# Optimization experiments

Measured on AMD Instinct MI355X. Metric: run time of the kernel, lower is better.

## Reference

```python
"""Hybrid bidirectional encoder block (one macaron layer + final RMSNorm).

Per layer (pre-RMSNorm everywhere, plain residual adds):
  x = x + 1/2 * SwiGLU_1(RMSNorm(x))
  h = RMSNorm(x); p = h @ W_in  (single combined projection, columns partitioned)
      MLA head group    : q-latent | kv-latent | shared decoupled rotary key
      dilated head group: q | k | v
  x = x + W_out( concat[ RMSNorm_g(MLA(p)), RMSNorm_g(DilatedSWA(p)) ] )
  x = x + 1/2 * SwiGLU_2(RMSNorm(x))
y = RMSNorm(x)

Input  x: (BATCH, SEQ, D_MODEL) float32.  Output: (BATCH, SEQ, D_MODEL).
All per-layer parameters carry a leading DEPTH axis.
"""
import jax, jax.numpy as jnp
from jax import lax
import numpy as np

D_MODEL = 1024
BATCH = 32
SEQ = 2048
DEPTH = 1

D_MIX = D_MODEL
HEAD_DIM = 64
N_MLA_HEADS = D_MIX // 2 // HEAD_DIM
N_DIL_HEADS = D_MIX // 2 // HEAD_DIM
MLA_NOPE_DIM = HEAD_DIM
MLA_ROPE_DIM = HEAD_DIM // 2
MLA_V_DIM = HEAD_DIM
MLA_Q_LORA = 3 * D_MODEL // 8
MLA_KV_LORA = D_MODEL // 4
D_MLA_OUT = N_MLA_HEADS * MLA_V_DIM
D_DIL_OUT = N_DIL_HEADS * HEAD_DIM
D_IN_PROJ = MLA_Q_LORA + MLA_KV_LORA + MLA_ROPE_DIM + 3 * D_DIL_OUT
IN_SPLITS = (MLA_Q_LORA, MLA_Q_LORA + MLA_KV_LORA, MLA_Q_LORA + MLA_KV_LORA + MLA_ROPE_DIM)
DIL_PAIRS = ((128, 1), (512, 4), (2048, 16))
PARTIAL_ROT_DIM = HEAD_DIM // 4
ROPE_THETA = 500000.0
D_FF = ((8 * D_MODEL // 3 + 255) // 256) * 256
Q_BLOCK = 128
NORM_EPS = 1e-6
MASK_VALUE = -1e30


def rms_norm(x, g):
    xf = x.astype(jnp.float32)
    y = xf * lax.rsqrt(jnp.mean(xf * xf, axis=-1, keepdims=True) + NORM_EPS)
    return (y * g.astype(jnp.float32)).astype(x.dtype)


def swiglu(x, w_gate, w_up, w_down):
    return (jax.nn.silu(x @ w_gate) * (x @ w_up)) @ w_down


def rope_tables(seq, rot_dim, dtype):
    half = rot_dim // 2
    inv_freq = ROPE_THETA ** (-jnp.arange(half, dtype=jnp.float32) * (2.0 / rot_dim))
    ang = jnp.arange(seq, dtype=jnp.float32)[:, None] * inv_freq[None, :]
    return jnp.cos(ang).astype(dtype), jnp.sin(ang).astype(dtype)


def apply_rope(x, cos, sin):
    half = cos.shape[-1]
    c = cos[:, None, :]
    s = sin[:, None, :]
    x1 = x[..., :half]
    x2 = x[..., half:2 * half]
    return jnp.concatenate([x1 * c - x2 * s, x2 * c + x1 * s, x[..., 2 * half:]], axis=-1)


def dense_attention(q, k, v):
    b, s, h, dk = q.shape
    nb = s // Q_BLOCK
    scale = dk ** -0.5
    qb = q.reshape(b, nb, Q_BLOCK, h, dk).transpose(1, 0, 2, 3, 4)

    def one_block(qblk):
        sc = jnp.einsum('bqhd,bkhd->bhqk', qblk, k, preferred_element_type=jnp.float32) * scale
        p = jax.nn.softmax(sc, axis=-1)
        return jnp.einsum('bhqk,bkhd->bqhd', p.astype(v.dtype), v)

    out = lax.map(one_block, qb)
    return out.transpose(1, 0, 2, 3, 4).reshape(b, s, h, v.shape[-1])


def banded_attention(q, k, v, half):
    L, dh = q.shape[-2], q.shape[-1]
    lead = q.shape[:-2]
    blk = min(Q_BLOCK, L)
    nb = -(-L // blk)
    lp = nb * blk
    span = blk + 2 * half
    pad_lead = [(0, 0)] * len(lead)
    qp = jnp.pad(q, pad_lead + [(0, lp - L), (0, 0)])
    kp = jnp.pad(k, pad_lead + [(half, lp - L + half), (0, 0)])
    vp = jnp.pad(v, pad_lead + [(half, lp - L + half), (0, 0)])
    idx = np.arange(nb)[:, None] * blk + np.arange(span)[None, :]
    kb = jnp.take(kp, idx, axis=-2)
    vb = jnp.take(vp, idx, axis=-2)
    qb = qp.reshape(*lead, nb, blk, dh)
    sc = jnp.einsum('...nqd,...nkd->...nqk', qb, kb, preferred_element_type=jnp.float32) * (dh ** -0.5)
    key_pos = idx - half
    t = np.arange(span)[None, :]
    qi = np.arange(blk)[:, None]
    band = (t >= qi) & (t <= qi + 2 * half)
    valid = (key_pos >= 0) & (key_pos < L)
    mask = band[None, :, :] & valid[:, None, :]
    sc = jnp.where(mask, sc, MASK_VALUE)
    m = jnp.max(sc, axis=-1, keepdims=True)
    p = jnp.exp(sc - m)
    denom = jnp.sum(p, axis=-1, keepdims=True)
    o = jnp.einsum('...nqk,...nkd->...nqd', (p / denom).astype(v.dtype), vb)
    lse = (m + jnp.log(denom))[..., 0]
    o = o.reshape(*lead, lp, dh)[..., :L, :]
    lse = lse.reshape(*lead, lp)[..., :L]
    return o, lse


def dilated_attention(q, k, v):
    b, s, h, dh = q.shape
    outs, lses = [], []
    for window, dil in DIL_PAIRS:
        L = s // dil

        def strided(t):
            return t.reshape(b, L, dil, h, dh).transpose(0, 2, 3, 1, 4)

        o, lse = banded_attention(strided(q), strided(k), strided(v), window // (2 * dil))
        outs.append(o.transpose(0, 3, 1, 2, 4).reshape(b, s, h, dh))
        lses.append(lse.transpose(0, 3, 1, 2).reshape(b, s, h))
    w = jax.nn.softmax(jnp.stack(lses, axis=0), axis=0)
    return jnp.einsum('nbsh,nbshd->bshd', w.astype(q.dtype), jnp.stack(outs, axis=0))


def _dense(key, fan_in, fan_out):
    return jax.random.normal(key, (DEPTH, fan_in, fan_out), jnp.float32) * fan_in ** -0.5


def _gain(key, dim):
    return 1.0 + 0.02 * jax.random.normal(key, (DEPTH, dim), jnp.float32)


def setup_inputs(seed: int = 0) -> dict:
    key = jax.random.key(seed)
    ks = jax.random.split(key, 20)
    return {
        "x": jax.random.normal(ks[0], (BATCH, SEQ, D_MODEL), jnp.float32),
        "ffn1_norm": _gain(ks[1], D_MODEL),
        "ffn1_w_gate": _dense(ks[2], D_MODEL, D_FF),
        "ffn1_w_up": _dense(ks[3], D_MODEL, D_FF),
        "ffn1_w_down": _dense(ks[4], D_FF, D_MODEL),
        "mix_norm": _gain(ks[5], D_MODEL),
        "w_in": _dense(ks[6], D_MODEL, D_IN_PROJ),
        "mla_q_norm": _gain(ks[7], MLA_Q_LORA),
        "mla_w_uq": _dense(ks[8], MLA_Q_LORA, N_MLA_HEADS * (MLA_NOPE_DIM + MLA_ROPE_DIM)),
        "mla_kv_norm": _gain(ks[9], MLA_KV_LORA),
        "mla_w_ukv": _dense(ks[10], MLA_KV_LORA, N_MLA_HEADS * (MLA_NOPE_DIM + MLA_V_DIM)),
        "mla_out_norm": _gain(ks[11], D_MLA_OUT),
        "dil_out_norm": _gain(ks[12], D_DIL_OUT),
        "w_out": _dense(ks[13], D_MIX, D_MODEL),
        "ffn2_norm": _gain(ks[14], D_MODEL),
        "ffn2_w_gate": _dense(ks[15], D_MODEL, D_FF),
        "ffn2_w_up": _dense(ks[16], D_MODEL, D_FF),
        "ffn2_w_down": _dense(ks[17], D_FF, D_MODEL),
        "final_norm": 1.0 + 0.02 * jax.random.normal(ks[18], (D_MODEL,), jnp.float32),
    }


def reference(x, ffn1_norm, ffn1_w_gate, ffn1_w_up, ffn1_w_down, mix_norm, w_in,
              mla_q_norm, mla_w_uq, mla_kv_norm, mla_w_ukv, mla_out_norm, dil_out_norm,
              w_out, ffn2_norm, ffn2_w_gate, ffn2_w_up, ffn2_w_down, final_norm):
    b, s, _ = x.shape
    cos_p, sin_p = rope_tables(s, PARTIAL_ROT_DIM, x.dtype)
    cos_m, sin_m = rope_tables(s, MLA_ROPE_DIM, x.dtype)
    for l in range(DEPTH):
        x = x + 0.5 * swiglu(rms_norm(x, ffn1_norm[l]), ffn1_w_gate[l], ffn1_w_up[l], ffn1_w_down[l])

        h = rms_norm(x, mix_norm[l])
        proj = h @ w_in[l]
        c_q, c_kv, k_rope, qkv_dil = jnp.split(proj, IN_SPLITS, axis=-1)

        q = (rms_norm(c_q, mla_q_norm[l]) @ mla_w_uq[l]).reshape(b, s, N_MLA_HEADS, MLA_NOPE_DIM + MLA_ROPE_DIM)
        q_mla = jnp.concatenate([q[..., :MLA_NOPE_DIM], apply_rope(q[..., MLA_NOPE_DIM:], cos_m, sin_m)], axis=-1)
        kv = (rms_norm(c_kv, mla_kv_norm[l]) @ mla_w_ukv[l]).reshape(b, s, N_MLA_HEADS, MLA_NOPE_DIM + MLA_V_DIM)
        k_nope = kv[..., :MLA_NOPE_DIM]
        v_mla = kv[..., MLA_NOPE_DIM:]
        k_r = apply_rope(k_rope[:, :, None, :], cos_m, sin_m)
        k_mla = jnp.concatenate([k_nope, jnp.broadcast_to(k_r, (b, s, N_MLA_HEADS, MLA_ROPE_DIM))], axis=-1)
        o_mla = dense_attention(q_mla, k_mla, v_mla).reshape(b, s, D_MLA_OUT)

        qkv = qkv_dil.reshape(b, s, 3, N_DIL_HEADS, HEAD_DIM)
        q_d = apply_rope(qkv[:, :, 0], cos_p, sin_p)
        k_d = apply_rope(qkv[:, :, 1], cos_p, sin_p)
        v_d = qkv[:, :, 2]
        o_dil = dilated_attention(q_d, k_d, v_d).reshape(b, s, D_DIL_OUT)

        mixed = jnp.concatenate([rms_norm(o_mla, mla_out_norm[l]), rms_norm(o_dil, dil_out_norm[l])], axis=-1)
        x = x + mixed @ w_out[l]

        x = x + 0.5 * swiglu(rms_norm(x, ffn2_norm[l]), ffn2_w_gate[l], ffn2_w_up[l], ffn2_w_down[l])
    return rms_norm(x, final_norm)
```

## Files before the change

### kernel.hip

```cpp
#include <hip/hip_runtime.h>
#include <hip/hip_cooperative_groups.h>
#include <cmath>
#include <cstdio>
#include <cstdint>
namespace pg8 {
#define PG8_LAS __attribute__((address_space(3)))
typedef unsigned short bf16_t;
typedef short bf16x8 __attribute__((ext_vector_type(8)));
typedef float f32x4 __attribute__((ext_vector_type(4)));
typedef unsigned u32x4 __attribute__((ext_vector_type(4)));
constexpr int BM = 256, BK = 64, HALF = 128, HTB = HALF * BK * 2  , STAGE_BYTES = 8 * HTB, NXCD = 8, WGM = 8;

__host__ __device__ __forceinline__ int lds_byte(int r, int c) { const int st = (r >> 4) * 2 + (c >> 5), rr = r & 15, cc = c & 31, ob = rr * 64 + cc * 2; return st * 1024 + (ob ^ (((ob >> 9) & 1) << 5)); }
__host__ __device__ __forceinline__ void stage_rc(int b, int& R, int& C) { const int st = b / 1024, sb = b % 1024, swz = sb ^ (((sb >> 9) & 1) << 5); R = (st >> 1) * 16 + swz / 64; C = (st & 1) * 32 + (swz % 64) / 2; }
__host__ __device__ __forceinline__ int perm32(int rho) { const int n = rho >> 4, i = rho & 15; return 8 * (i >> 2) + 4 * n + (i & 3); }

struct Unit { int pm, pn; };
struct Gemm { const bf16_t* A; const bf16_t* Bt; int M, N, K; };

struct StaticOrder {
    int nM, nN, nwg, G, c;
    __host__ __device__ void init(int M, int N, int G_, int c_) { nM = M / BM; nN = N / BM; nwg = nM * nN; G = G_; c = c_; }
    __host__ __device__ bool next(int i, Unit& u) const {
        const long L = (long)i * G + c; if (L >= nwg) return false;
// ... 122 lines not shown
#undef PG8_LDB
#undef PG8_MMA
#undef PG8_WAIT_V
#undef PG8_WAIT_L
#undef PG8_BAR
#undef PG8_SCHED
}
}

namespace cg = cooperative_groups;

#define LAS __attribute__((address_space(3)))
typedef unsigned short bf16_t;
typedef float f32x4 __attribute__((ext_vector_type(4)));
typedef float f32x16 __attribute__((ext_vector_type(16)));
typedef short bf16x8 __attribute__((ext_vector_type(8)));
typedef short s16x4 __attribute__((ext_vector_type(4)));
typedef unsigned u32x2 __attribute__((ext_vector_type(2)));
typedef unsigned u32x4 __attribute__((ext_vector_type(4)));
using pg8::Unit;
typedef float f32x2_t __attribute__((ext_vector_type(2))); typedef __bf16 bf16x2_t __attribute__((ext_vector_type(2)));
__device__ __forceinline__ unsigned cvt_pk_bf16(float lo, float hi) { const f32x2_t v = {lo, hi}; const bf16x2_t b = __builtin_convertvector(v, bf16x2_t); return __builtin_bit_cast(unsigned, b); }

constexpr int NT = 65536, SEQ = 2048, DM = 1024, FF = 2816, NWAVES = 8;
constexpr float EPS = 1e-6f, LOG2E = 1.4426950408889634f;
constexpr float QSCALE_D = 0.125f * LOG2E;
constexpr float QSCALE_M = 0.10206207261596577f * LOG2E;

constexpr size_t MiB = 1u << 20;
constexpr size_t WS_W1GU = 0, WS_W1D = 11 * MiB, WS_W2GU = 17 * MiB, WS_W2D = 28 * MiB, WS_WIN = 34 * MiB, WS_WUQ = 39 * MiB, WS_WUKV = 40 * MiB, WS_WOUT = 41 * MiB;
constexpr size_t WS_ROPE = 43 * MiB;
constexpr size_t WS_SS0 = 44 * MiB, WS_SS1 = 48 * MiB, WS_SS2 = 52 * MiB, WS_SS3 = 56 * MiB, WS_SSQ = 60 * MiB, WS_SSKV = 62 * MiB;
constexpr size_t WS_BAR = 63 * MiB;
constexpr size_t WS_XB = 64 * MiB;
constexpr size_t WS_KVM = WS_XB;
constexpr size_t WS_H = 192 * MiB;
constexpr size_t WS_OD0 = 192 * MiB, WS_OD1 = 256 * MiB, WS_OD2 = 320 * MiB, WS_OMIX = 384 * MiB, WS_LSE = 512 * MiB;
constexpr size_t WS_QD = 544 * MiB, WS_KD = 608 * MiB, WS_VD = 672 * MiB, WS_CQ = 736 * MiB, WS_CKV = 784 * MiB, WS_KR = 816 * MiB, WS_QM = 820 * MiB, WS_END = 916 * MiB;

__device__ __forceinline__ float fast_exp2(float x) { return __builtin_amdgcn_exp2f(x); }
__device__ __forceinline__ float fast_rcp(float x) { return __builtin_amdgcn_rcpf(x); }
__device__ __forceinline__ float bf2f(unsigned short b) { return __uint_as_float((unsigned)b << 16); }
__device__ __forceinline__ float sum4(f32x4 a) { return (a[0] + a[1]) + (a[2] + a[3]); }
__device__ __forceinline__ float sq4(f32x4 a) { return (a[0] * a[0] + a[1] * a[1]) + (a[2] * a[2] + a[3] * a[3]); }
__device__ __forceinline__ float rstd_parts16(const float* ss, int row, float invn) {
    const f32x4* p = (const f32x4*)(ss + (size_t)row * 16);
    const float s = (sum4(p[0]) + sum4(p[1])) + (sum4(p[2]) + sum4(p[3]));
    return rsqrtf(s * invn + EPS);
}

#define EPI_RELANE() int fr, fq; { int t_ = threadIdx.x; asm volatile("" : "+v"(t_)); fr = t_ & 15; fq = (t_ >> 4) & 3; }
struct EpiGateUp {
    static constexpr bool PERM = true, AFTER_DRAIN = false;
    bf16_t* H; const float* ss;
    __device__ __forceinline__ void operator()(const f32x4 (&acc)[2][2][4][2], const Unit& u, int wr, int wc, int fr_in, int fq_in) const {
        EPI_RELANE();
        const int row0 = u.pm * 256 + wr * 64 + fr, col = u.pn * 128 + wc * 32 + 8 * fq;
#pragma unroll
        for (int ai = 0; ai < 2; ++ai)
#pragma unroll
            for (int m = 0; m < 4; ++m) {
                const int row = row0 + ai * 128 + m * 16;
                const float rs = rstd_parts16(ss, row, 1.0f / 1024.0f);
                float o[8];
#pragma unroll
                for (int n = 0; n < 2; ++n)
#pragma unroll
                    for (int j = 0; j < 4; ++j) {
                        const float g = acc[ai][0][m][n][j] * rs, up = acc[ai][1][m][n][j] * rs;
                        o[4 * n + j] = g * fast_rcp(1.0f + fast_exp2(-g * LOG2E)) * up;
                    }
                u32x4 w; w.x = cvt_pk_bf16(o[0], o[1]); w.y = cvt_pk_bf16(o[2], o[3]); w.z = cvt_pk_bf16(o[4], o[5]); w.w = cvt_pk_bf16(o[6], o[7]);
                *(u32x4*)(H + (size_t)row * FF + col) = w;
            }
    }
};
struct EpiResid {
    static constexpr bool PERM = false, AFTER_DRAIN = false;
    bf16_t* xb; float* ss; float alpha;
    __device__ __forceinline__ void operator()(const f32x4 (&acc)[2][2][4][2], const Unit& u, int wr, int wc, int fr_in, int fq_in) const {
        EPI_RELANE();
        const int row0 = u.pm * 256 + wr * 64 + fr, col0 = u.pn * 256 + wc * 32 + 4 * fq;
#pragma unroll
        for (int ai = 0; ai < 2; ++ai)
#pragma unroll
            for (int m = 0; m < 4; ++m) {
                const int row = row0 + ai * 128 + m * 16; float sq = 0.f;
#pragma unroll
                for (int bj = 0; bj < 2; ++bj)
#pragma unroll
                    for (int n = 0; n < 2; ++n) {
                        u32x2* p = (u32x2*)(xb + (size_t)row * DM + col0 + bj * 128 + n * 16);
                        const u32x2 bw = *p;
                        const f32x4 b = {__uint_as_float(bw.x << 16), __uint_as_float(bw.x & 0xffff0000u), __uint_as_float(bw.y << 16), __uint_as_float(bw.y & 0xffff0000u)};
                        const f32x4 v = b + acc[ai][bj][m][n] * alpha; sq += sq4(v);
                        u32x2 w; w.x = cvt_pk_bf16(v[0], v[1]); w.y = cvt_pk_bf16(v[2], v[3]); *p = w;
                    }
                sq += __shfl_xor(sq, 16); sq += __shfl_xor(sq, 32);
                if (fq == 0) ss[(size_t)row * 16 + u.pn * 4 + wc] = sq;
            }
    }
};
struct EpiFinal {
    static constexpr bool PERM = false, AFTER_DRAIN = false;
    const bf16_t* xb; float* X; float* ss; unsigned* cnt; const float* gfin; LAS float* tab;
    __device__ __forceinline__ void operator()(f32x4 (&acc)[2][2][4][2], const Unit& u, int wr, int wc, int fr_in, int fq_in) const {
        EPI_RELANE();
        int tid = threadIdx.x; asm volatile("" : "+v"(tid));
        const int row0 = u.pm * 256 + wr * 64 + fr, col0 = u.pn * 256 + wc * 32 + 4 * fq;
#pragma unroll
        for (int ai = 0; ai < 2; ++ai)
#pragma unroll
            for (int m = 0; m < 4; ++m) {
                const int row = row0 + ai * 128 + m * 16; float sq = 0.f;
#pragma unroll
                for (int bj = 0; bj < 2; ++bj)
#pragma unroll
                    for (int n = 0; n < 2; ++n) {
                        const u32x2 bw = *(const u32x2*)(xb + (size_t)row * DM + col0 + bj * 128 + n * 16);
                        const f32x4 b = {__uint_as_float(bw.x << 16), __uint_as_float(bw.x & 0xffff0000u), __uint_as_float(bw.y << 16), __uint_as_float(bw.y & 0xffff0000u)};
                        const f32x4 v = b + acc[ai][bj][m][n] * 0.5f; acc[ai][bj][m][n] = v; sq += sq4(v);
                    }
                sq += __shfl_xor(sq, 16); sq += __shfl_xor(sq, 32);
                if (fq == 0) ss[(size_t)row * 16 + u.pn * 4 + wc] = sq;
            }
        asm volatile("s_waitcnt vmcnt(0)" ::: "memory");
        __syncthreads();
        if (tid == 0) {
            unsigned* c = cnt + 64 * u.pm;
            __builtin_amdgcn_fence(__ATOMIC_RELEASE, "agent"); asm volatile("s_waitcnt vmcnt(0)" ::: "memory");
            __hip_atomic_fetch_add(c, 1u, __ATOMIC_RELAXED, __HIP_MEMORY_SCOPE_AGENT);
            unsigned sp = 0;
            while (__hip_atomic_load(c, __ATOMIC_RELAXED, __HIP_MEMORY_SCOPE_AGENT) < 4u) { __builtin_amdgcn_s_sleep(2); if (++sp > (1u << 22)) break; }
            __builtin_amdgcn_fence(__ATOMIC_ACQUIRE, "agent"); asm volatile("s_waitcnt vmcnt(0)" ::: "memory");
        }
        __syncthreads();
        if (tid < 256) tab[tid] = rstd_parts16(ss, u.pm * 256 + tid, 1.0f / 1024.0f);
        __syncthreads();
#pragma unroll
        for (int ai = 0; ai < 2; ++ai)
#pragma unroll
            for (int m = 0; m < 4; ++m) {
                const int r = ai * 128 + wr * 64 + m * 16 + fr; const float rs = tab[r];
#pragma unroll
                for (int bj = 0; bj < 2; ++bj)
#pragma unroll
                    for (int n = 0; n < 2; ++n) {
                        const int col = col0 + bj * 128 + n * 16;
                        const f32x4 g = *(const f32x4*)(gfin + col);
                        *(f32x4*)(X + (size_t)(u.pm * 256 + r) * DM + col) = acc[ai][bj][m][n] * rs * g;
                    }
            }
    }
};
struct EpiInProj {
    static constexpr bool PERM = false, AFTER_DRAIN = false;
    const float* ss1; bf16_t *QD, *KD, *VD, *CQ, *CKV, *KR; float *SSQ, *SSKV; const float *cosm, *sinm, *cosp, *sinp;
    __device__ __forceinline__ void operator()(const f32x4 (&acc)[2][2][4][2], const Unit& u, int wr, int wc, int fr_in, int fq_in) const {
        EPI_RELANE();
        const int row0 = u.pm * 256 + wr * 64 + fr, pn = u.pn;
#pragma unroll
        for (int ai = 0; ai < 2; ++ai)
#pragma unroll
            for (int m = 0; m < 4; ++m) {
                const int row = row0 + ai * 128 + m * 16, pos = row & (SEQ - 1);
                const float rs = rstd_parts16(ss1, row, 1.0f / 1024.0f);
                if (pn < 6) {
                    bf16_t* dst = QD + (size_t)(pn >> 1) * ((size_t)NT * 512) + (size_t)row * 512 + (pn & 1) * 256 + wc * 32 + 4 * fq;
                    const float sc = pn < 2 ? rs * QSCALE_D : rs;
                    const bool rope = (pn < 4) && ((wc & 1) == 0);
#pragma unroll
                    for (int bj = 0; bj < 2; ++bj)
#pragma unroll
                        for (int n = 0; n < 2; ++n) {
                            f32x4 v = acc[ai][bj][m][n] * sc;
                            if (n == 0 && rope) {
                                f32x4 pv; pv[0] = __shfl_xor(v[0], 32); pv[1] = __shfl_xor(v[1], 32); pv[2] = __shfl_xor(v[2], 32); pv[3] = __shfl_xor(v[3], 32);
                                const f32x4 c = *(const f32x4*)(cosp + pos * 8 + 4 * (fq & 1)), s = *(const f32x4*)(sinp + pos * 8 + 4 * (fq & 1));
                                v = (fq < 2) ? (v * c - pv * s) : (v * c + pv * s);
                            }
                            u32x2 w; w.x = cvt_pk_bf16(v[0], v[1]); w.y = cvt_pk_bf16(v[2], v[3]);
                            *(u32x2*)(dst + bj * 128 + n * 16) = w;
                        }
                } else if (pn == 6 || pn == 8) {
                    bf16_t* dst = CQ + (pn == 6 ? (size_t)row * 384 : (size_t)NT * 384 + (size_t)row * 256) + wc * 32 + 4 * fq; float sq = 0.f;
#pragma unroll
                    for (int bj = 0; bj < 2; ++bj)
#pragma unroll
                        for (int n = 0; n < 2; ++n) {
                            const f32x4 v = acc[ai][bj][m][n] * rs; sq += sq4(v);
                            u32x2 w; w.x = cvt_pk_bf16(v[0], v[1]); w.y = cvt_pk_bf16(v[2], v[3]);
                            *(u32x2*)(dst + bj * 128 + n * 16) = w;
                        }
                    sq += __shfl_xor(sq, 16); sq += __shfl_xor(sq, 32);
                    if (fq == 0) SSQ[(pn == 6 ? (size_t)row * 8 : (size_t)NT * 8 + (size_t)row * 4) + wc] = sq;
                } else {
                    bf16_t* dst = CQ + (size_t)row * 384 + 256 + wc * 32 + 4 * fq; float sq = 0.f;
#pragma unroll
                    for (int n = 0; n < 2; ++n) {
                        const f32x4 v = acc[ai][0][m][n] * rs; sq += sq4(v);
                        u32x2 w; w.x = cvt_pk_bf16(v[0], v[1]); w.y = cvt_pk_bf16(v[2], v[3]);
                        *(u32x2*)(dst + n * 16) = w;
                    }
                    sq += __shfl_xor(sq, 16); sq += __shfl_xor(sq, 32);
                    if (fq == 0) SSQ[(size_t)row * 8 + 4 + wc] = sq;
                    if (wc == 0) {
                        const f32x4 x1 = acc[ai][1][m][0] * rs, x2 = acc[ai][1][m][1] * rs;
                        const f32x4 c = *(const f32x4*)(cosm + pos * 16 + 4 * fq), s = *(const f32x4*)(sinm + pos * 16 + 4 * fq);
                        const f32x4 o1 = x1 * c - x2 * s, o2 = x2 * c + x1 * s;
                        u32x2 w1, w2; w1.x = cvt_pk_bf16(o1[0], o1[1]); w1.y = cvt_pk_bf16(o1[2], o1[3]); w2.x = cvt_pk_bf16(o2[0], o2[1]); w2.y = cvt_pk_bf16(o2[2], o2[3]);
                        *(u32x2*)(KR + (size_t)row * 32 + 4 * fq) = w1; *(u32x2*)(KR + (size_t)row * 32 + 16 + 4 * fq) = w2;
                    }
                }
            }
    }
};
struct EpiQ {
    static constexpr bool PERM = false, AFTER_DRAIN = false;
    const float* ssq; bf16_t* QM; const float *cosm, *sinm;
    __device__ __forceinline__ void operator()(const f32x4 (&acc)[2][2][4][2], const Unit& u, int wr, int wc, int fr_in, int fq_in) const {
        EPI_RELANE();
        const int row0 = u.pm * 256 + wr * 64 + fr;
#pragma unroll
        for (int ai = 0; ai < 2; ++ai)
#pragma unroll
            for (int m = 0; m < 4; ++m) {
                const int row = row0 + ai * 128 + m * 16, pos = row & (SEQ - 1);
                const f32x4* p = (const f32x4*)(ssq + (size_t)row * 8);
                const float rs = rsqrtf((sum4(p[0]) + sum4(p[1])) * (1.0f / 384.0f) + EPS) * QSCALE_M;
#pragma unroll
                for (int bj = 0; bj < 2; ++bj) {
                    const int g32 = 8 * u.pn + 4 * bj + wc;
                    bf16_t* dst = QM + (size_t)row * 768 + 32 * g32 + 4 * fq;
                    f32x4 v0 = acc[ai][bj][m][0] * rs, v1 = acc[ai][bj][m][1] * rs;
                    if (g32 % 3 == 2) {
                        const f32x4 c = *(const f32x4*)(cosm + pos * 16 + 4 * fq), s = *(const f32x4*)(sinm + pos * 16 + 4 * fq);
                        const f32x4 o1 = v0 * c - v1 * s, o2 = v1 * c + v0 * s; v0 = o1; v1 = o2;
                    }
                    u32x2 w0, w1; w0.x = cvt_pk_bf16(v0[0], v0[1]); w0.y = cvt_pk_bf16(v0[2], v0[3]); w1.x = cvt_pk_bf16(v1[0], v1[1]); w1.y = cvt_pk_bf16(v1[2], v1[3]);
                    *(u32x2*)dst = w0; *(u32x2*)(dst + 16) = w1;
                }
            }
    }
};
struct EpiKV {
    static constexpr bool PERM = true, AFTER_DRAIN = false;
    const float* sskv; bf16_t* KVM;
    __device__ __forceinline__ void operator()(const f32x4 (&acc)[2][2][4][2], const Unit& u, int wr, int wc, int fr_in, int fq_in) const {
        EPI_RELANE();
        const int row0 = u.pm * 256 + wr * 64 + fr, col = u.pn * 256 + wc * 32 + 8 * fq;
#pragma unroll
        for (int ai = 0; ai < 2; ++ai)
#pragma unroll
            for (int m = 0; m < 4; ++m) {
                const int row = row0 + ai * 128 + m * 16;
                const float rs = rsqrtf(sum4(*(const f32x4*)(sskv + (size_t)row * 4)) * (1.0f / 256.0f) + EPS);
#pragma unroll
                for (int bj = 0; bj < 2; ++bj) {
                    const f32x4 v0 = acc[ai][bj][m][0] * rs, v1 = acc[ai][bj][m][1] * rs;
                    u32x4 w; w.x = cvt_pk_bf16(v0[0], v0[1]); w.y = cvt_pk_bf16(v0[2], v0[3]); w.z = cvt_pk_bf16(v1[0], v1[1]); w.w = cvt_pk_bf16(v1[2], v1[3]);
                    *(u32x4*)(KVM + (size_t)row * 1024 + col + bj * 128) = w;
                }
            }
    }
};

constexpr int ATT_VS = 144;
constexpr int ATT_TILE = 64 * 208 + 64 * ATT_VS;
constexpr int ATT_OST = 2 * ATT_TILE, ATT_WSC = ATT_OST + NWAVES * 4096;
static_assert(ATT_WSC + NWAVES * 256 <= 131072, "attention LDS");
static_assert(WS_KD == WS_QD + (size_t)NT * 512 * 2 && WS_VD == WS_KD + (size_t)NT * 512 * 2 && WS_CKV == WS_CQ + (size_t)NT * 384 * 2 && WS_SSKV == WS_SSQ + (size_t)NT * 8 * 4, "buffers addressed relative to each other");
__device__ __forceinline__ int crow(int r, int hi) { return (r & 3) + 8 * (r >> 2) + 4 * hi; }
__device__ __forceinline__ bf16x8 pack8(const f32x16& p, int b) {
    u32x4 w; w.x = cvt_pk_bf16(p[b], p[b + 1]); w.y = cvt_pk_bf16(p[b + 2], p[b + 3]); w.z = cvt_pk_bf16(p[b + 4], p[b + 5]); w.w = cvt_pk_bf16(p[b + 6], p[b + 7]);
    return __builtin_bit_cast(bf16x8, w);
}
typedef short v4i16_t __attribute__((ext_vector_type(4)));
__device__ __forceinline__ s16x4 vtr(LAS const unsigned char* p) { return __builtin_bit_cast(s16x4, __builtin_amdgcn_ds_read_tr16_b64_v4i16((LAS v4i16_t*)p)); }

struct AttnIO {
    const bf16_t *QM, *KVM, *KR; bf16_t* OMIX;
    const bf16_t *QD, *KD, *VD; bf16_t* OD; float* LSE;
};

template <bool DIL>
__device__ __forceinline__ void attn_unit(LAS unsigned char* lds, const AttnIO& io, int unit) {
    constexpr int DK = DIL ? 64 : 96, KS = DK * 2 + 16, NKS = DK / 16;
    int tid_ = threadIdx.x; asm volatile("" : "+v"(tid_));
    const int tid = tid_, lane = tid & 63, wid = __builtin_amdgcn_readfirstlane(tid >> 6), r32 = lane & 31, hi = lane >> 5;
    int b, h, ntiles, tlo, thi, kofs = 0, L = SEQ, dil = 1, res = 0, resu = 0, br = 0, q0 = 0, pq;
    if constexpr (!DIL) {
        const int bh = unit >> 3, qb = unit & 7; b = bh >> 3; h = bh & 7; ntiles = 32; tlo = 0; thi = 32; q0 = qb * 256; pq = q0 + wid * 32 + r32;
    } else {
        const int bh = unit / 24, k = unit % 24, j = k & 7; br = k >> 3; b = bh >> 3; h = bh & 7;
        if (br == 0) { dil = 1; L = 2048; resu = 0; q0 = 256 * j; }
        else if (br == 1) { dil = 4; L = 512; resu = j >> 1; q0 = 256 * (j & 1); }
        else { dil = 16; L = 128; resu = 2 * j; q0 = 0; }
        if (br < 2) { ntiles = 6; tlo = wid >> 1; thi = tlo + 3; kofs = q0 - 64; pq = q0 + wid * 32 + r32; res = resu; }
        else { const int hw = wid >> 2; ntiles = 4; tlo = 2 * hw; thi = tlo + 2; kofs = -128 * hw; pq = (wid & 3) * 32 + r32; res = resu + hw; }
    }
    const int pq0 = pq - r32;
    const size_t kb = (size_t)b * SEQ;
    bf16x8 qf[NKS];
    {
        const bf16_t* qp = DIL ? io.QD + (kb + (size_t)pq * dil + res) * 512 + h * 64 : io.QM + (kb + pq) * 768 + h * 96;
#pragma unroll
        for (int ks = 0; ks < NKS; ++ks) qf[ks] = *(const bf16x8*)(qp + ks * 16 + hi * 8);
    }
    const int lrow = tid >> 3, lch = tid & 7, rrow = (tid >> 2) & 63, rch = tid & 3;
    u32x4 gkA, gvA, grA = (u32x4){0u, 0u, 0u, 0u}, gkB, gvB, grB = (u32x4){0u, 0u, 0u, 0u};
#define ATT_TOK(t) \
        const int s_ = 64 * (t) + lrow; size_t tok_; \
        if (br < 2) { int p_ = q0 - 64 + s_; p_ = p_ < 0 ? 0 : (p_ > L - 1 ? L - 1 : p_); tok_ = kb + (size_t)p_ * dil + resu; } \
        else { tok_ = kb + (size_t)(s_ & 127) * 16 + (size_t)(resu + (s_ >> 7)); }
#define ATT_GLOADK(t, GK, GR) do { \
        if constexpr (!DIL) { \
            GK = *(const u32x4*)(io.KVM + (kb + 64 * (t) + lrow) * 1024 + h * 128 + lch * 8); \
            GR = *(const u32x4*)(io.KR + (kb + 64 * (t) + rrow) * 32 + rch * 8); \
        } else { ATT_TOK(t) GK = *(const u32x4*)(io.KD + tok_ * 512 + h * 64 + lch * 8); } } while (0)
#define ATT_GLOADV(t, GV) do { \
        if constexpr (!DIL) { GV = *(const u32x4*)(io.KVM + (kb + 64 * (t) + lrow) * 1024 + h * 128 + 64 + lch * 8); } \
        else { ATT_TOK(t) GV = *(const u32x4*)(io.VD + tok_ * 512 + h * 64 + lch * 8); } } while (0)
#define ATT_LSTOREK(buf, GK, GR) do { \
        LAS unsigned char* Kb_ = lds + (buf) * ATT_TILE; \
        *(LAS u32x4*)(Kb_ + lrow * KS + lch * 16) = GK; \
        if constexpr (!DIL) { *(LAS u32x4*)(Kb_ + rrow * KS + 128 + rch * 16) = GR; } } while (0)
#define ATT_LSTOREV(buf, GV) do { *(LAS u32x4*)(lds + (buf) * ATT_TILE + 64 * KS + lrow * ATT_VS + lch * 16) = GV; } while (0)
#define ATT_SB() __builtin_amdgcn_sched_barrier(0)
    LAS float* wsc = (LAS float*)(lds + ATT_WSC + wid * 256);
    f32x16 o0 = {}, o1 = {}, negm = {};
    float mref = 0.f, lrun = 0.f; bool started = false;
    const int krow = (r32 & 19) | ((r32 & 4) << 1) | ((r32 & 8) >> 1);
    const int koff = krow * KS + hi * 16;
    const int i16 = lane & 15, g16 = lane >> 4;
    const int voff = 64 * KS + (8 * hi + (i16 >> 2)) * ATT_VS + (16 * (g16 & 1) + 4 * (i16 & 3)) * 2;
    ATT_GLOADK(0, gkA, grA); ATT_GLOADV(0, gvA); ATT_GLOADK(1, gkB, grB); ATT_LSTOREK(0, gkA, grA); ATT_LSTOREV(0, gvA); ATT_LSTOREK(1, gkB, grB);
    ATT_GLOADK(2, gkB, grB); ATT_GLOADV(1, gvB);
    __syncthreads();
    f32x16 c0, c1;
    if (tlo == 0) {
        c0 = negm; c1 = negm;
#pragma unroll
        for (int ks = 0; ks < NKS; ++ks) {
            const bf16x8 a0 = *(LAS const bf16x8*)(lds + koff + ks * 32), a1 = *(LAS const bf16x8*)(lds + koff + 32 * KS + ks * 32);
            c0 = __builtin_amdgcn_mfma_f32_32x32x16_bf16(a0, qf[ks], c0, 0, 0, 0); c1 = __builtin_amdgcn_mfma_f32_32x32x16_bf16(a1, qf[ks], c1, 0, 0, 0);
        }
    } else { c0 = negm; c1 = negm; }
    __syncthreads();
    for (int t2 = 0; t2 < ntiles; t2 += 2) {
      { const int t = t2;
        ATT_GLOADK(min(t + 3, ntiles - 1), gkA, grA);
        ATT_GLOADV(min(t + 2, ntiles - 1), gvA);
        const bool doP = (t >= tlo) && (t < thi), doS = (t + 1 >= tlo) && (t + 1 < thi);
        LAS const unsigned char* Kn = lds + ((t + 1) & 1) * ATT_TILE + koff;
        LAS const unsigned char* Vc = lds + (t & 1) * ATT_TILE + voff;
        f32x16 n0 = negm, n1 = negm;
        if (doP) {
            if constexpr (DIL) {
                const int P0 = 64 * t + kofs;
                const bool full = (P0 >= pq0 - 33) && (P0 + 63 <= pq0 + 64) && (P0 >= 0) && (P0 + 63 < L);
                if (!full) {
                    const int lo = max(pq - 64, 0) - P0 - 8 * hi, span = min(pq + 64, L - 1) - max(pq - 64, 0);
#pragma unroll
                    for (int r = 0; r < 16; ++r) {
                        const int i0 = 16 * (r >> 3) + (r & 7);
                        c0[r] = ((unsigned)(i0 - lo) <= (unsigned)span) ? c0[r] : -INFINITY;
                        c1[r] = ((unsigned)(i0 + 32 - lo) <= (unsigned)span) ? c1[r] : -INFINITY;
                    }
                }
            }
            float ma = fmaxf(fmaxf(c0[0], c0[1]), c1[0]), mb = fmaxf(fmaxf(c0[2], c0[3]), c1[1]);
            ma = fmaxf(fmaxf(ma, c1[2]), c1[3]);
#pragma unroll
            for (int r = 4; r < 16; r += 4) { ma = fmaxf(fmaxf(ma, c0[r]), c0[r + 1]); mb = fmaxf(fmaxf(mb, c0[r + 2]), c0[r + 3]); ma = fmaxf(fmaxf(ma, c1[r]), c1[r + 1]); mb = fmaxf(fmaxf(mb, c1[r + 2]), c1[r + 3]); }
            float rm = fmaxf(ma, mb);
            { auto rr = __builtin_amdgcn_permlane32_swap(__float_as_uint(rm), __float_as_uint(rm), false, false); rm = fmaxf(__uint_as_float(rr[0]), __uint_as_float(rr[1])); }
            const float dl = (rm > -1e30f && (!started || rm > 8.f)) ? rm : 0.f;
            started = started || (rm > -1e30f);
            const bool resc = __any(dl != 0.f);
            if (resc) {
                mref += dl;
// ... 457 lines not shown
        for (int it = gw; it < NITEMS; it += NGW) {
            int r = it;
            if (r < 2 * (2 * I_GU + I_D)) {
                const int f = r / (2 * I_GU + I_D); r -= f * (2 * I_GU + I_D);
                const float* gg = f ? g_ffn2 : g_ffn1; const float* wg = f ? w2g : w1g; const float* wu = f ? w2u : w1u; const float* wd = f ? w2d : w1d;
                bf16_t* GU = f ? W2GU : W1GU; bf16_t* DD = f ? W2D : W1D;
                if (r < 2 * I_GU) { const int s = r >= I_GU; const int q = s ? r - I_GU : r; const int kb_ = q / 88, nb = q % 88, n0 = 32 * nb;
                    tr_block(s ? wu : wg, 1024, FF, gg, GU, 64 * kb_, n0, 256 * (n0 >> 7) + 128 * s + (n0 & 127), scr, lane); }
                else { r -= 2 * I_GU; const int kb_ = r / 32, nb = r % 32; tr_block(wd, FF, 1024, nullptr, DD, 64 * kb_, 32 * nb, 32 * nb, scr, lane); }
                continue;
            }
            r -= 2 * (2 * I_GU + I_D);
            if (r < I_IN) { const int kb_ = r / 69, nb = r % 69, n0 = 32 * nb;
                int dst;
                if (n0 < 384) dst = 1536 + n0; else if (n0 < 640) dst = 2048 + (n0 - 384); else if (n0 < 672) dst = 1920 + (n0 - 640);
                else if (n0 < 1184) dst = n0 - 672; else if (n0 < 1696) dst = 512 + (n0 - 1184); else dst = 1024 + (n0 - 1696);
                tr_block(w_in, 1024, 2208, g_mix, WIN, 64 * kb_, n0, dst, scr, lane); continue; }
            r -= I_IN;
            if (r < I_UQ) { const int kb_ = r / 24, nb = r % 24; tr_block(w_uq, 384, 768, g_q, WUQ, 64 * kb_, 32 * nb, 32 * nb, scr, lane); continue; }
            r -= I_UQ;
            if (r < I_UKV) { const int kb_ = r / 32, nb = r % 32; tr_block(w_ukv, 256, 1024, g_kv, WUKV, 64 * kb_, 32 * nb, 32 * nb, scr, lane); continue; }
            r -= I_UKV;
            { const int kb_ = r / 32, nb = r % 32, k0 = 64 * kb_; tr_block(w_out, 1024, 1024, k0 < 512 ? g_mo : g_do - 512, WOUT, k0, 32 * nb, 32 * nb, scr, lane); }
        }
        for (int i = bx * 512 + tid; i < 96 * 1024 / 8; i += G * 512) *(u32x4*)(WIN + (size_t)1952 * 1024 + (size_t)i * 8) = (u32x4){0u, 0u, 0u, 0u};
        for (int i = bx * 512 + tid; i < 2048 * 24; i += G * 512) {
            int pos, fi; float invf; float *cdst, *sdst;
            if (i < 2048 * 16) { pos = i >> 4; fi = i & 15; invf = exp2f(-(float)fi * (1.0f / 16.0f) * 18.931568569324174f); cdst = COSM + i; sdst = SINM + i; }
            else { const int k = i - 2048 * 16; pos = k >> 3; fi = k & 7; invf = exp2f(-(float)fi * (1.0f / 8.0f) * 18.931568569324174f); cdst = COSP + k; sdst = SINP + k; }
            const float ang = (float)pos * invf;
            const double rev = (double)ang * 0.15915494309189535; const float fr_ = (float)(rev - floor(rev));
            *cdst = __builtin_amdgcn_cosf(fr_); *sdst = __builtin_amdgcn_sinf(fr_);
        }
        for (int row0 = gw * 4; row0 < NT; row0 += NGW * 4) {
            f32x4 v[4][4];
#pragma unroll
            for (int q = 0; q < 4; ++q) { const f32x4* xr = (const f32x4*)(x + (size_t)(row0 + q) * DM) + lane;
#pragma unroll
                for (int j = 0; j < 4; ++j) v[q][j] = xr[64 * j]; }
#pragma unroll
            for (int q = 0; q < 4; ++q) {
                float sacc = 0.f; unsigned long long* o8 = (unsigned long long*)(XB + (size_t)(row0 + q) * DM) + lane;
#pragma unroll
                for (int j = 0; j < 4; ++j) { sacc += sq4(v[q][j]); o8[64 * j] = (unsigned long long)cvt_pk_bf16(v[q][j][0], v[q][j][1]) | ((unsigned long long)cvt_pk_bf16(v[q][j][2], v[q][j][3]) << 32); }
                sacc = wave_sum(sacc);
                if (lane < 16) SS0[(size_t)(row0 + q) * 16 + lane] = lane == 0 ? sacc : 0.f;
            }
        }
    }
    grid.sync();
    const XcdBarrier xb = xcd_barrier_post(xb_words, xb_st);
    {
        pg8::Gemm g{XB, W1GU, NT, 2 * FF, DM}; pg8::StaticOrder S; S.init(NT, 2 * FF, G, bx);
        EpiGateUp E{HB, SS0};
        pg8::gemm_phase<EpiGateUp, pg8::StaticOrder, true, true>(lds, g, S, E);
    }
    xcd_barrier(xb);
    {
        pg8::Gemm g{HB, W1D, NT, DM, FF}; pg8::StaticOrder S; S.init(NT, DM, G, bx);
        EpiResid E{XB, SS1, 0.5f};
        pg8::gemm_phase<EpiResid, pg8::StaticOrder, true, true>(lds, g, S, E);
    }
    xcd_barrier(xb);
    {
        pg8::Gemm g{XB, WIN, NT, 2304, DM}; pg8::StaticOrder S; S.init(NT, 2304, G, bx);
        EpiInProj E{SS1, QD, KD, VD, CQ, CKV, KR, SSQ, SSKV, COSM, SINM, COSP, SINP};
        pg8::gemm_phase<EpiInProj, pg8::StaticOrder, true, true>(lds, g, S, E);
    }
    xcd_barrier(xb);
    {
        { pg8::Gemm g{CQ, WUQ, NT, 768, 384}; pg8::StaticOrder S; S.init(NT, 768, G, bx); EpiQ E{SSQ, QM, COSM, SINM};
          pg8::gemm_phase<EpiQ, pg8::StaticOrder, true, true>(lds, g, S, E); }
        { pg8::Gemm g{CKV, WUKV, NT, 1024, 256}; pg8::StaticOrder S; S.init(NT, 1024, G, bx); EpiKV E{SSKV, KVM};
          pg8::gemm_phase<EpiKV, pg8::StaticOrder, true, true>(lds, g, S, E); }
        __syncthreads();
        AttnIO io{QM, KVM, KR, OMIX, QD, KD, VD, OD, LSE};
        dil_phase(lds, io, bx, G);
    }
    xcd_barrier(xb);
    {
        AttnIO io{QM, KVM, KR, OMIX, QD, KD, VD, OD, LSE};
        for (int u = bx; u < 256 * 8; u += G) attn_unit<false>(lds, io, u);
    }
    xcd_barrier(xb);
    for (int row = gw; row < NT; row += NGW) {
        {
            u32x4* p = (u32x4*)(OMIX + (size_t)row * 1024 + lane * 8); const u32x4 w = *p; float v[8];
#pragma unroll
            for (int e = 0; e < 4; ++e) { v[2 * e] = __uint_as_float(w[e] << 16); v[2 * e + 1] = __uint_as_float(w[e] & 0xffff0000u); }
            float s = 0.f;
#pragma unroll
            for (int e = 0; e < 8; ++e) s += v[e] * v[e];
            const float rs = rsqrtf(wave_sum(s) * (1.0f / 512.0f) + EPS);
            u32x4 o; o.x = cvt_pk_bf16(v[0] * rs, v[1] * rs); o.y = cvt_pk_bf16(v[2] * rs, v[3] * rs); o.z = cvt_pk_bf16(v[4] * rs, v[5] * rs); o.w = cvt_pk_bf16(v[6] * rs, v[7] * rs);
            *p = o;
        }
        {
            const int hd = lane >> 3;
            const float l0 = LSE[((size_t)0 * NT + row) * 8 + hd], l1 = LSE[((size_t)1 * NT + row) * 8 + hd], l2 = LSE[((size_t)2 * NT + row) * 8 + hd];
            const float mx = fmaxf(l0, fmaxf(l1, l2));
            float w0 = fast_exp2(l0 - mx), w1 = fast_exp2(l1 - mx), w2 = fast_exp2(l2 - mx);
            const float inv = 1.0f / (w0 + w1 + w2); w0 *= inv; w1 *= inv; w2 *= inv;
            float v[8];
#pragma unroll
            for (int e = 0; e < 8; ++e) v[e] = 0.f;
#pragma unroll
            for (int n = 0; n < 3; ++n) {
                const u32x4 w = *(const u32x4*)(OD + (size_t)n * NT * 512 + (size_t)row * 512 + lane * 8); const float wn = n == 0 ? w0 : (n == 1 ? w1 : w2);
#pragma unroll
                for (int e = 0; e < 4; ++e) { v[2 * e] += wn * __uint_as_float(w[e] << 16); v[2 * e + 1] += wn * __uint_as_float(w[e] & 0xffff0000u); }
            }
            float s = 0.f;
#pragma unroll
            for (int e = 0; e < 8; ++e) s += v[e] * v[e];
            const float rs = rsqrtf(wave_sum(s) * (1.0f / 512.0f) + EPS);
            u32x4 o; o.x = cvt_pk_bf16(v[0] * rs, v[1] * rs); o.y = cvt_pk_bf16(v[2] * rs, v[3] * rs); o.z = cvt_pk_bf16(v[4] * rs, v[5] * rs); o.w = cvt_pk_bf16(v[6] * rs, v[7] * rs);
            *(u32x4*)(OMIX + (size_t)row * 1024 + 512 + lane * 8) = o;
        }
    }
    xcd_barrier(xb);
    {
        pg8::Gemm g{OMIX, WOUT, NT, DM, DM}; pg8::StaticOrder S; S.init(NT, DM, G, bx);
        EpiResid E{XB, SS2, 1.0f};
        pg8::gemm_phase<EpiResid, pg8::StaticOrder, true, true>(lds, g, S, E);
    }
    xcd_barrier(xb);
    {
        pg8::Gemm g{XB, W2GU, NT, 2 * FF, DM}; pg8::StaticOrder S; S.init(NT, 2 * FF, G, bx);
        EpiGateUp E{HB, SS2};
        pg8::gemm_phase<EpiGateUp, pg8::StaticOrder, true, true>(lds, g, S, E);
    }
    xcd_barrier(xb);
    {
        pg8::Gemm g{HB, W2D, NT, DM, FF}; pg8::StaticOrder S; S.init(NT, DM, G, bx);
        EpiFinal E{XB, X, SS3, pan_cnt, g_fin, (LAS float*)(lds + 131072)};
        pg8::gemm_phase<EpiFinal, pg8::StaticOrder, true, true>(lds, g, S, E);
    }
}

extern "C" void kernel_launch(void* const* d_in, const int* in_sizes, int n_in, void* d_out, int out_size, void* d_ws, size_t ws_size, hipStream_t stream) {
    constexpr int LDS_BYTES = 147456; static_assert(DIL_LDS + 64 <= LDS_BYTES, "LDS map");
    static int grid = 0;
    if (grid == 0) {
        if (n_in != 19 || in_sizes[0] != NT * DM || out_size != NT * DM || ws_size < WS_END) {
            fprintf(stderr, "kernel_launch: unexpected problem geometry (n_in %d, in0 %d, out %d, ws %zu); nothing launched\n", n_in, n_in > 0 ? in_sizes[0] : -1, out_size, ws_size); grid = -1; return; }
        int dev = 0, cus = 0, per_cu = 0;
        hipGetDevice(&dev); hipDeviceGetAttribute(&cus, hipDeviceAttributeMultiprocessorCount, dev);
        if (hipFuncSetAttribute((const void*)mk_fwd, hipFuncAttributeMaxDynamicSharedMemorySize, LDS_BYTES) != hipSuccess) { fprintf(stderr, "kernel_launch: hipFuncSetAttribute failed\n"); grid = -1; return; }
        if (hipOccupancyMaxActiveBlocksPerMultiprocessor(&per_cu, (const void*)mk_fwd, NWAVES * 64, LDS_BYTES) != hipSuccess || per_cu < 1) { fprintf(stderr, "kernel_launch: occupancy query says %d blocks per CU\n", per_cu); per_cu = 1; }
        (void)hipGetLastError();
        grid = cus;
    }
    if (grid < 0) return;
    Args a{};
    for (int i = 0; i < 19; ++i) a.in[i] = (const float*)d_in[i];
    a.out = (float*)d_out; a.ws = (unsigned char*)d_ws;
    void* args[] = {&a};
    hipError_t e = hipLaunchCooperativeKernel((const void*)mk_fwd, dim3(grid), dim3(NWAVES * 64), args, LDS_BYTES, stream);
    if (e != hipSuccess) fprintf(stderr, "kernel_launch: cooperative launch failed: %s (grid %d)\n", hipGetErrorString(e), grid);
}
```

Before: 3.732 ms.

## Precompute per-row rstd in LDS, prefetch residuals and rope tables, retune attention

GEMM epilogues (gate/up, in-proj, Q, KV) now compute each tile's per-row RMSNorm rstd once into an LDS table behind a __syncthreads, instead of every lane re-reading and reducing the partial sums. The residual epilogues load all bf16 residual values up front so the loads overlap, and the in-proj epilogue preloads cos/sin vectors. Separately, the attention V stride in LDS is widened from 144 to 192 and the sched_barrier in the attention loop is removed. The changes add block barriers, raise register pressure and change the LDS layout.

```diff
diff --git a/kernel.hip b/kernel.hip
--- a/kernel.hip
+++ b/kernel.hip
@@ -198,26 +198,29 @@
 #define EPI_RELANE() int fr, fq; { int t_ = threadIdx.x; asm volatile("" : "+v"(t_)); fr = t_ & 15; fq = (t_ >> 4) & 3; }
 struct EpiGateUp {
     static constexpr bool PERM = true, AFTER_DRAIN = false;
-    bf16_t* H; const float* ss;
+    bf16_t* H; const float* ss; LAS float* tab;
     __device__ __forceinline__ void operator()(const f32x4 (&acc)[2][2][4][2], const Unit& u, int wr, int wc, int fr_in, int fq_in) const {
         EPI_RELANE();
-        const int row0 = u.pm * 256 + wr * 64 + fr, col = u.pn * 128 + wc * 32 + 8 * fq;
+        int tid = threadIdx.x; asm volatile("" : "+v"(tid));
+        if (tid < 256) tab[tid] = rstd_parts16(ss, u.pm * 256 + tid, 1.0f / 1024.0f);
+        __syncthreads();
+        const int r0 = wr * 64 + fr, col = u.pn * 128 + wc * 32 + 8 * fq;
 #pragma unroll
         for (int ai = 0; ai < 2; ++ai)
 #pragma unroll
             for (int m = 0; m < 4; ++m) {
-                const int row = row0 + ai * 128 + m * 16;
-                const float rs = rstd_parts16(ss, row, 1.0f / 1024.0f);
+                const int r = r0 + ai * 128 + m * 16;
+                const float rs = tab[r], nrs = -rs * LOG2E;
                 float o[8];
 #pragma unroll
                 for (int n = 0; n < 2; ++n)
 #pragma unroll
                     for (int j = 0; j < 4; ++j) {
-                        const float g = acc[ai][0][m][n][j] * rs, up = acc[ai][1][m][n][j] * rs;
-                        o[4 * n + j] = g * fast_rcp(1.0f + fast_exp2(-g * LOG2E)) * up;
+                        const float ga = acc[ai][0][m][n][j];
+                        o[4 * n + j] = (ga * rs) * fast_rcp(1.0f + fast_exp2(ga * nrs)) * (acc[ai][1][m][n][j] * rs);
                     }
                 u32x4 w; w.x = cvt_pk_bf16(o[0], o[1]); w.y = cvt_pk_bf16(o[2], o[3]); w.z = cvt_pk_bf16(o[4], o[5]); w.w = cvt_pk_bf16(o[6], o[7]);
-                *(u32x4*)(H + (size_t)row * FF + col) = w;
+                *(u32x4*)(H + (size_t)(u.pm * 256 + r) * FF + col) = w;
             }
     }
 };
@@ -227,6 +230,15 @@
     __device__ __forceinline__ void operator()(const f32x4 (&acc)[2][2][4][2], const Unit& u, int wr, int wc, int fr_in, int fq_in) const {
         EPI_RELANE();
         const int row0 = u.pm * 256 + wr * 64 + fr, col0 = u.pn * 256 + wc * 32 + 4 * fq;
+        u32x2 bws[2][4][2][2];
+#pragma unroll
+        for (int ai = 0; ai < 2; ++ai)
+#pragma unroll
+            for (int m = 0; m < 4; ++m)
+#pragma unroll
+                for (int bj = 0; bj < 2; ++bj)
+#pragma unroll
+                    for (int n = 0; n < 2; ++n) bws[ai][m][bj][n] = *(const u32x2*)(xb + (size_t)(row0 + ai * 128 + m * 16) * DM + col0 + bj * 128 + n * 16);
 #pragma unroll
         for (int ai = 0; ai < 2; ++ai)
 #pragma unroll
@@ -237,7 +249,7 @@
 #pragma unroll
                     for (int n = 0; n < 2; ++n) {
                         u32x2* p = (u32x2*)(xb + (size_t)row * DM + col0 + bj * 128 + n * 16);
-                        const u32x2 bw = *p;
+                        const u32x2 bw = bws[ai][m][bj][n];
                         const f32x4 b = {__uint_as_float(bw.x << 16), __uint_as_float(bw.x & 0xffff0000u), __uint_as_float(bw.y << 16), __uint_as_float(bw.y & 0xffff0000u)};
                         const f32x4 v = b + acc[ai][bj][m][n] * alpha; sq += sq4(v);
                         u32x2 w; w.x = cvt_pk_bf16(v[0], v[1]); w.y = cvt_pk_bf16(v[2], v[3]); *p = w;
@@ -254,6 +266,15 @@
         EPI_RELANE();
         int tid = threadIdx.x; asm volatile("" : "+v"(tid));
         const int row0 = u.pm * 256 + wr * 64 + fr, col0 = u.pn * 256 + wc * 32 + 4 * fq;
+        u32x2 bws[2][4][2][2];
+#pragma unroll
+        for (int ai = 0; ai < 2; ++ai)
+#pragma unroll
+            for (int m = 0; m < 4; ++m)
+#pragma unroll
+                for (int bj = 0; bj < 2; ++bj)
+#pragma unroll
+                    for (int n = 0; n < 2; ++n) bws[ai][m][bj][n] = *(const u32x2*)(xb + (size_t)(row0 + ai * 128 + m * 16) * DM + col0 + bj * 128 + n * 16);
 #pragma unroll
         for (int ai = 0; ai < 2; ++ai)
 #pragma unroll
@@ -263,7 +284,7 @@
                 for (int bj = 0; bj < 2; ++bj)
 #pragma unroll
                     for (int n = 0; n < 2; ++n) {
-                        const u32x2 bw = *(const u32x2*)(xb + (size_t)row * DM + col0 + bj * 128 + n * 16);
+                        const u32x2 bw = bws[ai][m][bj][n];
                         const f32x4 b = {__uint_as_float(bw.x << 16), __uint_as_float(bw.x & 0xffff0000u), __uint_as_float(bw.y << 16), __uint_as_float(bw.y & 0xffff0000u)};
                         const f32x4 v = b + acc[ai][bj][m][n] * 0.5f; acc[ai][bj][m][n] = v; sq += sq4(v);
                     }
@@ -301,16 +322,28 @@
 };
 struct EpiInProj {
     static constexpr bool PERM = false, AFTER_DRAIN = false;
-    const float* ss1; bf16_t *QD, *KD, *VD, *CQ, *CKV, *KR; float *SSQ, *SSKV; const float *cosm, *sinm, *cosp, *sinp;
+    const float* ss1; bf16_t *QD, *KD, *VD, *CQ, *CKV, *KR; float *SSQ, *SSKV; const float *cosm, *sinm, *cosp, *sinp; LAS float* tab;
     __device__ __forceinline__ void operator()(const f32x4 (&acc)[2][2][4][2], const Unit& u, int wr, int wc, int fr_in, int fq_in) const {
         EPI_RELANE();
+        { int tid = threadIdx.x; asm volatile("" : "+v"(tid)); if (tid < 256) tab[tid] = rstd_parts16(ss1, u.pm * 256 + tid, 1.0f / 1024.0f); }
         const int row0 = u.pm * 256 + wr * 64 + fr, pn = u.pn;
+        const bool ropeP = (pn < 4) && ((wc & 1) == 0), ropeM = (pn == 7) && (wc == 0);
+        f32x4 cs[2][4], sn[2][4];
+        if (ropeP || ropeM) {
+#pragma unroll
+            for (int ai = 0; ai < 2; ++ai)
+#pragma unroll
+                for (int m = 0; m < 4; ++m) { const int pos = (row0 + ai * 128 + m * 16) & (SEQ - 1);
+                    const float* cp = ropeP ? cosp + pos * 8 + 4 * (fq & 1) : cosm + pos * 16 + 4 * fq; const float* sp = ropeP ? sinp + pos * 8 + 4 * (fq & 1) : sinm + pos * 16 + 4 * fq;
+                    cs[ai][m] = *(const f32x4*)cp; sn[ai][m] = *(const f32x4*)sp; }
+        }
+        __syncthreads();
 #pragma unroll
         for (int ai = 0; ai < 2; ++ai)
 #pragma unroll
             for (int m = 0; m < 4; ++m) {
                 const int row = row0 + ai * 128 + m * 16, pos = row & (SEQ - 1);
-                const float rs = rstd_parts16(ss1, row, 1.0f / 1024.0f);
+                const float rs = tab[ai * 128 + wr * 64 + m * 16 + fr];
                 if (pn < 6) {
                     bf16_t* dst = QD + (size_t)(pn >> 1) * ((size_t)NT * 512) + (size_t)row * 512 + (pn & 1) * 256 + wc * 32 + 4 * fq;
                     const float sc = pn < 2 ? rs * QSCALE_D : rs;
@@ -322,7 +355,7 @@
                             f32x4 v = acc[ai][bj][m][n] * sc;
                             if (n == 0 && rope) {
                                 f32x4 pv; pv[0] = __shfl_xor(v[0], 32); pv[1] = __shfl_xor(v[1], 32); pv[2] = __shfl_xor(v[2], 32); pv[3] = __shfl_xor(v[3], 32);
-                                const f32x4 c = *(const f32x4*)(cosp + pos * 8 + 4 * (fq & 1)), s = *(const f32x4*)(sinp + pos * 8 + 4 * (fq & 1));
+                                const f32x4 c = cs[ai][m], s = sn[ai][m];
                                 v = (fq < 2) ? (v * c - pv * s) : (v * c + pv * s);
                             }
                             u32x2 w; w.x = cvt_pk_bf16(v[0], v[1]); w.y = cvt_pk_bf16(v[2], v[3]);
@@ -352,7 +385,7 @@
                     if (fq == 0) SSQ[(size_t)row * 8 + 4 + wc] = sq;
                     if (wc == 0) {
                         const f32x4 x1 = acc[ai][1][m][0] * rs, x2 = acc[ai][1][m][1] * rs;
-                        const f32x4 c = *(const f32x4*)(cosm + pos * 16 + 4 * fq), s = *(const f32x4*)(sinm + pos * 16 + 4 * fq);
+                        const f32x4 c = cs[ai][m], s = sn[ai][m];
                         const f32x4 o1 = x1 * c - x2 * s, o2 = x2 * c + x1 * s;
                         u32x2 w1, w2; w1.x = cvt_pk_bf16(o1[0], o1[1]); w1.y = cvt_pk_bf16(o1[2], o1[3]); w2.x = cvt_pk_bf16(o2[0], o2[1]); w2.y = cvt_pk_bf16(o2[2], o2[3]);
                         *(u32x2*)(KR + (size_t)row * 32 + 4 * fq) = w1; *(u32x2*)(KR + (size_t)row * 32 + 16 + 4 * fq) = w2;
@@ -363,23 +396,26 @@
 };
 struct EpiQ {
     static constexpr bool PERM = false, AFTER_DRAIN = false;
-    const float* ssq; bf16_t* QM; const float *cosm, *sinm;
+    const float* ssq; bf16_t* QM; const float *cosm, *sinm; LAS float* tab;
     __device__ __forceinline__ void operator()(const f32x4 (&acc)[2][2][4][2], const Unit& u, int wr, int wc, int fr_in, int fq_in) const {
         EPI_RELANE();
         const int row0 = u.pm * 256 + wr * 64 + fr;
-#pragma unroll
-        for (int ai = 0; ai < 2; ++ai)
+        { int tid = threadIdx.x; asm volatile("" : "+v"(tid));
+          if (tid < 256) { const f32x4* p = (const f32x4*)(ssq + (size_t)(u.pm * 256 + tid) * 8); tab[tid] = rsqrtf((sum4(p[0]) + sum4(p[1])) * (1.0f / 384.0f) + EPS) * QSCALE_M; } }
+        __syncthreads();
+#pragma unroll
+        for (int ai = 0; ai < 2; ++ai) {
 #pragma unroll
             for (int m = 0; m < 4; ++m) {
-                const int row = row0 + ai * 128 + m * 16, pos = row & (SEQ - 1);
-                const f32x4* p = (const f32x4*)(ssq + (size_t)row * 8);
-                const float rs = rsqrtf((sum4(p[0]) + sum4(p[1])) * (1.0f / 384.0f) + EPS) * QSCALE_M;
+                const int row = row0 + ai * 128 + m * 16;
+                const float rs = tab[ai * 128 + wr * 64 + m * 16 + fr];
 #pragma unroll
                 for (int bj = 0; bj < 2; ++bj) {
                     const int g32 = 8 * u.pn + 4 * bj + wc;
                     bf16_t* dst = QM + (size_t)row * 768 + 32 * g32 + 4 * fq;
                     f32x4 v0 = acc[ai][bj][m][0] * rs, v1 = acc[ai][bj][m][1] * rs;
                     if (g32 % 3 == 2) {
+                        const int pos = row & (SEQ - 1);
                         const f32x4 c = *(const f32x4*)(cosm + pos * 16 + 4 * fq), s = *(const f32x4*)(sinm + pos * 16 + 4 * fq);
                         const f32x4 o1 = v0 * c - v1 * s, o2 = v1 * c + v0 * s; v0 = o1; v1 = o2;
                     }
@@ -387,20 +423,23 @@
                     *(u32x2*)dst = w0; *(u32x2*)(dst + 16) = w1;
                 }
             }
+        }
     }
 };
 struct EpiKV {
     static constexpr bool PERM = true, AFTER_DRAIN = false;
-    const float* sskv; bf16_t* KVM;
+    const float* sskv; bf16_t* KVM; LAS float* tab;
     __device__ __forceinline__ void operator()(const f32x4 (&acc)[2][2][4][2], const Unit& u, int wr, int wc, int fr_in, int fq_in) const {
         EPI_RELANE();
+        { int tid = threadIdx.x; asm volatile("" : "+v"(tid)); if (tid < 256) tab[tid] = rsqrtf(sum4(*(const f32x4*)(sskv + (size_t)(u.pm * 256 + tid) * 4)) * (1.0f / 256.0f) + EPS); }
+        __syncthreads();
         const int row0 = u.pm * 256 + wr * 64 + fr, col = u.pn * 256 + wc * 32 + 8 * fq;
 #pragma unroll
         for (int ai = 0; ai < 2; ++ai)
 #pragma unroll
             for (int m = 0; m < 4; ++m) {
                 const int row = row0 + ai * 128 + m * 16;
-                const float rs = rsqrtf(sum4(*(const f32x4*)(sskv + (size_t)row * 4)) * (1.0f / 256.0f) + EPS);
+                const float rs = tab[ai * 128 + wr * 64 + m * 16 + fr];
 #pragma unroll
                 for (int bj = 0; bj < 2; ++bj) {
                     const f32x4 v0 = acc[ai][bj][m][0] * rs, v1 = acc[ai][bj][m][1] * rs;
@@ -411,7 +450,7 @@
     }
 };
 
-constexpr int ATT_VS = 144;
+constexpr int ATT_VS = 192;
 constexpr int ATT_TILE = 64 * 208 + 64 * ATT_VS;
 constexpr int ATT_OST = 2 * ATT_TILE, ATT_WSC = ATT_OST + NWAVES * 4096;
 static_assert(ATT_WSC + NWAVES * 256 <= 131072, "attention LDS");
@@ -472,7 +511,7 @@
         *(LAS u32x4*)(Kb_ + lrow * KS + lch * 16) = GK; \
         if constexpr (!DIL) { *(LAS u32x4*)(Kb_ + rrow * KS + 128 + rch * 16) = GR; } } while (0)
 #define ATT_LSTOREV(buf, GV) do { *(LAS u32x4*)(lds + (buf) * ATT_TILE + 64 * KS + lrow * ATT_VS + lch * 16) = GV; } while (0)
-#define ATT_SB() __builtin_amdgcn_sched_barrier(0)
+#define ATT_SB() do {} while (0)
     LAS float* wsc = (LAS float*)(lds + ATT_WSC + wid * 256);
     f32x16 o0 = {}, o1 = {}, negm = {};
     float mref = 0.f, lrun = 0.f; bool started = false;
@@ -1036,7 +1075,7 @@
     const XcdBarrier xb = xcd_barrier_post(xb_words, xb_st);
     {
         pg8::Gemm g{XB, W1GU, NT, 2 * FF, DM}; pg8::StaticOrder S; S.init(NT, 2 * FF, G, bx);
-        EpiGateUp E{HB, SS0};
+        EpiGateUp E{HB, SS0, (LAS float*)(lds + 131072)};
         pg8::gemm_phase<EpiGateUp, pg8::StaticOrder, true, true>(lds, g, S, E);
     }
     xcd_barrier(xb);
@@ -1048,14 +1087,14 @@
     xcd_barrier(xb);
     {
         pg8::Gemm g{XB, WIN, NT, 2304, DM}; pg8::StaticOrder S; S.init(NT, 2304, G, bx);
-        EpiInProj E{SS1, QD, KD, VD, CQ, CKV, KR, SSQ, SSKV, COSM, SINM, COSP, SINP};
+        EpiInProj E{SS1, QD, KD, VD, CQ, CKV, KR, SSQ, SSKV, COSM, SINM, COSP, SINP, (LAS float*)(lds + 131072)};
         pg8::gemm_phase<EpiInProj, pg8::StaticOrder, true, true>(lds, g, S, E);
     }
     xcd_barrier(xb);
     {
-        { pg8::Gemm g{CQ, WUQ, NT, 768, 384}; pg8::StaticOrder S; S.init(NT, 768, G, bx); EpiQ E{SSQ, QM, COSM, SINM};
+        { pg8::Gemm g{CQ, WUQ, NT, 768, 384}; pg8::StaticOrder S; S.init(NT, 768, G, bx); EpiQ E{SSQ, QM, COSM, SINM, (LAS float*)(lds + 131072)};
           pg8::gemm_phase<EpiQ, pg8::StaticOrder, true, true>(lds, g, S, E); }
-        { pg8::Gemm g{CKV, WUKV, NT, 1024, 256}; pg8::StaticOrder S; S.init(NT, 1024, G, bx); EpiKV E{SSKV, KVM};
+        { pg8::Gemm g{CKV, WUKV, NT, 1024, 256}; pg8::StaticOrder S; S.init(NT, 1024, G, bx); EpiKV E{SSKV, KVM, (LAS float*)(lds + 131072)};
           pg8::gemm_phase<EpiKV, pg8::StaticOrder, true, true>(lds, g, S, E); }
         __syncthreads();
         AttnIO io{QM, KVM, KR, OMIX, QD, KD, VD, OD, LSE};
@@ -1111,7 +1150,7 @@
     xcd_barrier(xb);
     {
         pg8::Gemm g{XB, W2GU, NT, 2 * FF, DM}; pg8::StaticOrder S; S.init(NT, 2 * FF, G, bx);
-        EpiGateUp E{HB, SS2};
+        EpiGateUp E{HB, SS2, (LAS float*)(lds + 131072)};
         pg8::gemm_phase<EpiGateUp, pg8::StaticOrder, true, true>(lds, g, S, E);
     }
     xcd_barrier(xb);
```

Result: faster. 3.594 ms (-3.7%).
